# Kernel tuning notes

Hardware: AMD Instinct MI355X
Metric: run time of the kernel (lower is better)

The kernel has to match this reference:

```python
"""Hybrid bidirectional encoder layer with parallel head groups (Hymba-style).

One layer = pre-RMSNorm -> one combined input projection whose columns are split
between (A) multi-head latent attention (low-rank q / kv latents, decoupled shared
rotary key, per-head QK RMSNorm, bidirectional softmax over all positions) and
(B) FNet Fourier mixing (real part of the orthonormal 2-D DFT over positions x
channels for each of 4 channel groups). Group outputs are RMS-normalised, concatenated
and sent through one output projection into the residual stream. Then pre-RMSNorm ->
PEER product-key retrieval of single-neuron experts (8 heads, top-16).

Inputs:  x_prompt (BATCH, SEQ, D_MODEL), x_sample (DEC_BATCH, DEC_SEQ, D_MODEL), weights.
Outputs: (y_prompt (BATCH, SEQ, D_MODEL), y_sample (DEC_BATCH, DEC_SEQ, D_MODEL)).
"""
import jax, jax.numpy as jnp
from jax import lax

D_MODEL = 1024
BATCH = 2
SEQ = 8192
DEPTH = 1
DEC_BATCH = 8
DEC_SEQ = 4096

N_HEADS = 8
QK_NOPE = 64
QK_ROPE = 32
QK_HEAD = QK_NOPE + QK_ROPE
V_HEAD = 64
Q_LORA = 384
KV_LORA = 256
ATTN_W = N_HEADS * V_HEAD
ROPE_THETA = 10000.0
Q_BLOCK = 128
FNET_W = D_MODEL - ATTN_W
FNET_GROUPS = 4
FNET_CH = FNET_W // FNET_GROUPS
IN_W = Q_LORA + KV_LORA + QK_ROPE + FNET_W
PEER_HEADS = 8
PEER_NKEYS = 128
PEER_EXPERTS = PEER_NKEYS * PEER_NKEYS
PEER_DKEY = 256
PEER_HALF = PEER_DKEY // 2
PEER_TOPK = 16
PEER_CHUNK = 128
EPS = 1e-6


def _rmsnorm(x, g):
    xf = x.astype(jnp.float32)
    y = xf * lax.rsqrt(jnp.mean(xf * xf, axis=-1, keepdims=True) + EPS)
    return (y * g.astype(jnp.float32)).astype(x.dtype)


def _rope(x, pos):
    half = QK_ROPE // 2
    freqs = 1.0 / (ROPE_THETA ** (jnp.arange(half, dtype=jnp.float32) / half))
    ang = pos[:, None] * freqs[None, :]
    cos = jnp.cos(ang)[None, :, None, :]
    sin = jnp.sin(ang)[None, :, None, :]
    xf = x.astype(jnp.float32)
    x1, x2 = xf[..., :half], xf[..., half:]
    return jnp.concatenate([x1 * cos - x2 * sin, x2 * cos + x1 * sin], axis=-1).astype(x.dtype)


def _mla(c_q, c_kv, k_r, q_lat_g, w_uq, kv_lat_g, w_ukv, q_head_g, k_head_g):
    B, S, _ = c_q.shape
    q = (_rmsnorm(c_q, q_lat_g) @ w_uq).reshape(B, S, N_HEADS, QK_HEAD)
    kv = (_rmsnorm(c_kv, kv_lat_g) @ w_ukv).reshape(B, S, N_HEADS, QK_NOPE + V_HEAD)
    k_nope, v = kv[..., :QK_NOPE], kv[..., QK_NOPE:]
    k = jnp.concatenate([k_nope, jnp.broadcast_to(k_r[:, :, None, :], (B, S, N_HEADS, QK_ROPE))], axis=-1)
    q = _rmsnorm(q, q_head_g)
    k = _rmsnorm(k, k_head_g)
    pos = jnp.arange(S, dtype=jnp.float32)
    q = jnp.concatenate([q[..., :QK_NOPE], _rope(q[..., QK_NOPE:], pos)], axis=-1)
    k = jnp.concatenate([k[..., :QK_NOPE], _rope(k[..., QK_NOPE:], pos)], axis=-1)
    nb = S // Q_BLOCK
    qb = q.reshape(B, nb, Q_BLOCK, N_HEADS, QK_HEAD).transpose(1, 0, 2, 3, 4)
    scale = QK_HEAD ** -0.5

    def block(qi):
        s = jnp.einsum('bqhd,bkhd->bhqk', qi, k).astype(jnp.float32) * scale
        p = jax.nn.softmax(s, axis=-1).astype(v.dtype)
        return jnp.einsum('bhqk,bkhd->bqhd', p, v)

    o = lax.map(block, qb)
    return o.transpose(1, 0, 2, 3, 4).reshape(B, S, ATTN_W)


def _fnet(f):
    B, S, _ = f.shape
    z = f.reshape(B, S, FNET_GROUPS, FNET_CH).astype(jnp.float32)
    y = jnp.fft.fft2(z, axes=(1, 3), norm='ortho').real
    return y.reshape(B, S, FNET_W).astype(f.dtype)


def _peer(h, w_pq, sub_keys, u, v):
    B, S, D = h.shape
    T = B * S
    t = h.reshape(T, D)
    q = (t @ w_pq).reshape(T, PEER_HEADS, 2, PEER_HALF)
    s = jnp.einsum('thcd,hcnd->thcn', q, sub_keys)
    sv, si = lax.top_k(s, PEER_TOPK)
    cand = (sv[:, :, 0, :, None] + sv[:, :, 1, None, :]).reshape(T, PEER_HEADS, PEER_TOPK * PEER_TOPK)
    cs, ci = lax.top_k(cand, PEER_TOPK)
    i1 = jnp.take_along_axis(si[:, :, 0, :], ci // PEER_TOPK, axis=-1)
    i2 = jnp.take_along_axis(si[:, :, 1, :], ci % PEER_TOPK, axis=-1)
    idx = (i1 * PEER_NKEYS + i2).reshape(T, PEER_HEADS * PEER_TOPK)
    g = jax.nn.softmax(cs.astype(jnp.float32), axis=-1).astype(h.dtype).reshape(T, PEER_HEADS * PEER_TOPK)
    nc = T // PEER_CHUNK
    tc = t.reshape(nc, PEER_CHUNK, D)
    ic = idx.reshape(nc, PEER_CHUNK, PEER_HEADS * PEER_TOPK)
    gc = g.reshape(nc, PEER_CHUNK, PEER_HEADS * PEER_TOPK)

    def retrieve(args):
        xt, it, gt = args
        a = jnp.einsum('td,tkd->tk', xt, u[it])
        a = jax.nn.gelu(a) * gt
        return jnp.einsum('tk,tkd->td', a, v[it])

    out = lax.map(retrieve, (tc, ic, gc))
    return out.reshape(B, S, D)


def _layer(x, attn_norm_g, w_in, q_lat_g, w_uq, kv_lat_g, w_ukv, q_head_g, k_head_g,
           attn_out_g, fnet_out_g, w_out, ffn_norm_g, peer_w_q, peer_sub_keys, peer_u, peer_v):
    h = _rmsnorm(x, attn_norm_g)
    p = h @ w_in
    o0 = Q_LORA
    o1 = o0 + KV_LORA
    o2 = o1 + QK_ROPE
    c_q, c_kv, k_r, f = p[..., :o0], p[..., o0:o1], p[..., o1:o2], p[..., o2:]
    a = _mla(c_q, c_kv, k_r, q_lat_g, w_uq, kv_lat_g, w_ukv, q_head_g, k_head_g)
    fm = _fnet(f)
    mixed = jnp.concatenate([_rmsnorm(a, attn_out_g), _rmsnorm(fm, fnet_out_g)], axis=-1)
    x = x + mixed @ w_out
    x = x + _peer(_rmsnorm(x, ffn_norm_g), peer_w_q, peer_sub_keys, peer_u, peer_v)
    return x


def _trunk(x, attn_norm_g, w_in, q_lat_g, w_uq, kv_lat_g, w_ukv, q_head_g, k_head_g,
           attn_out_g, fnet_out_g, w_out, ffn_norm_g, peer_w_q, peer_sub_keys, peer_u, peer_v):
    for l in range(DEPTH):
        x = _layer(x, attn_norm_g[l], w_in[l], q_lat_g[l], w_uq[l], kv_lat_g[l], w_ukv[l],
                   q_head_g[l], k_head_g[l], attn_out_g[l], fnet_out_g[l], w_out[l],
                   ffn_norm_g[l], peer_w_q[l], peer_sub_keys[l], peer_u[l], peer_v[l])
    return x


def setup_inputs(seed: int = 0) -> dict:
    key = jax.random.key(seed)
    ks = jax.random.split(key, 20)
    f32 = jnp.float32

    def nrm(k, shape, std):
        return jax.random.normal(k, shape, f32) * std

    def gain(k, n):
        return 1.0 + 0.02 * jax.random.normal(k, (DEPTH, n), f32)

    return {
        'x_prompt': jax.random.normal(ks[0], (BATCH, SEQ, D_MODEL), f32),
        'x_sample': jax.random.normal(ks[1], (DEC_BATCH, DEC_SEQ, D_MODEL), f32),
        'attn_norm_g': gain(ks[2], D_MODEL),
        'w_in': nrm(ks[3], (DEPTH, D_MODEL, IN_W), D_MODEL ** -0.5),
        'q_lat_g': gain(ks[4], Q_LORA),
        'w_uq': nrm(ks[5], (DEPTH, Q_LORA, N_HEADS * QK_HEAD), Q_LORA ** -0.5),
        'kv_lat_g': gain(ks[6], KV_LORA),
        'w_ukv': nrm(ks[7], (DEPTH, KV_LORA, N_HEADS * (QK_NOPE + V_HEAD)), KV_LORA ** -0.5),
        'q_head_g': gain(ks[8], QK_HEAD),
        'k_head_g': gain(ks[9], QK_HEAD),
        'attn_out_g': gain(ks[10], ATTN_W),
        'fnet_out_g': gain(ks[11], FNET_W),
        'w_out': nrm(ks[12], (DEPTH, D_MODEL, D_MODEL), D_MODEL ** -0.5),
        'ffn_norm_g': gain(ks[13], D_MODEL),
        'peer_w_q': nrm(ks[14], (DEPTH, D_MODEL, PEER_HEADS * PEER_DKEY), D_MODEL ** -0.5),
        'peer_sub_keys': nrm(ks[15], (DEPTH, PEER_HEADS, 2, PEER_NKEYS, PEER_HALF), PEER_HALF ** -0.5),
        'peer_u': nrm(ks[16], (DEPTH, PEER_EXPERTS, D_MODEL), D_MODEL ** -0.5),
        'peer_v': nrm(ks[17], (DEPTH, PEER_EXPERTS, D_MODEL), (PEER_HEADS * PEER_TOPK) ** -0.5),
    }


def reference(x_prompt, x_sample, attn_norm_g, w_in, q_lat_g, w_uq, kv_lat_g, w_ukv, q_head_g,
              k_head_g, attn_out_g, fnet_out_g, w_out, ffn_norm_g, peer_w_q, peer_sub_keys,
              peer_u, peer_v):
    y_prompt = _trunk(x_prompt, attn_norm_g, w_in, q_lat_g, w_uq, kv_lat_g, w_ukv, q_head_g,
                      k_head_g, attn_out_g, fnet_out_g, w_out, ffn_norm_g, peer_w_q,
                      peer_sub_keys, peer_u, peer_v)
    y_sample = _trunk(x_sample, attn_norm_g, w_in, q_lat_g, w_uq, kv_lat_g, w_ukv, q_head_g,
                      k_head_g, attn_out_g, fnet_out_g, w_out, ffn_norm_g, peer_w_q,
                      peer_sub_keys, peer_u, peer_v)
    return (y_prompt, y_sample)
```

## Files before the change

### kernel.hip

```cpp
#include <hip/hip_runtime.h>
#include <hip/hip_cooperative_groups.h>
#include <stdint.h>
#include <cstdio>
namespace cg = cooperative_groups;

#ifndef MK_COOP
#define MK_COOP 1
#endif

typedef unsigned short u16;
using bf16x8 = __attribute__((ext_vector_type(8))) short;
using f32x16 = __attribute__((ext_vector_type(16))) float;
using f32x4 = __attribute__((ext_vector_type(4))) float;
using f32x2 = __attribute__((ext_vector_type(2))) float;
using u32x4 = __attribute__((ext_vector_type(4))) unsigned;
using u32x2 = __attribute__((ext_vector_type(2))) unsigned;
typedef __bf16 bf2_t __attribute__((ext_vector_type(2)));

#define DI __device__ __forceinline__
#define MFMA(a, b, c) __builtin_amdgcn_mfma_f32_32x32x16_bf16((a), (b), (c), 0, 0, 0)

constexpr int T_TOK = 49152;
constexpr int TP = 16384;
constexpr float EPS = 1e-6f;
constexpr int NTHR = 256;
constexpr int LDS_BYTES = 65536 + 2048;
constexpr int GBUF = 32768;
constexpr float USCALE = 512.f, VSCALE = 256.f;

struct Params {
  const float *x0, *x1, *attn_norm_g, *w_in, *q_lat_g, *w_uq, *kv_lat_g, *w_ukv, *q_head_g, *k_head_g,
      *attn_out_g, *fnet_out_g, *w_out, *ffn_norm_g, *peer_w_q, *peer_sub_keys, *peer_u, *peer_v;
  float* out;
  u16 *WinT, *WuqT, *WukvT, *WoutT, *WpqT, *SK, *Wc, *WA64, *WA32, *WB;
  float *ropec, *ropes, *rstd1, *SSP, *SSA, *SSF, *SS2, *KR;
  u16 *Xb, *CQ, *CKV, *F, *Z1, *Vt, *Q1, *K1, *Qn, *Kn, *G1, *MIX, *X2b, *Qp;
  unsigned char *U8, *V8;
  int* IDX;
  float* G;
  unsigned* bar;
  float* misc;
};

DI unsigned cvtpk(float lo, float hi) {
  f32x2 v = {lo, hi};
  bf2_t b = __builtin_convertvector(v, bf2_t);
  return __builtin_bit_cast(unsigned, b);
}
DI u16 f2bf(float x) { return (u16)(cvtpk(x, 0.f) & 0xffffu); }
DI float bflo(unsigned w) { return __uint_as_float(w << 16); }
DI float bfhi(unsigned w) { return __uint_as_float(w & 0xffff0000u); }
DI int crow(int i, int h) { return (i & 3) + 8 * (i >> 2) + 4 * h; }
DI float red32(float v) {
  v += __shfl_xor(v, 1); v += __shfl_xor(v, 2); v += __shfl_xor(v, 4); v += __shfl_xor(v, 8); v += __shfl_xor(v, 16);
  return v;
}
DI float wave_sum(float v) { v = red32(v); v += __shfl_xor(v, 32); return v; }
DI const float* xrow(const Params& p, int t) {
  return t < TP ? p.x0 + (size_t)t * 1024 : p.x1 + (size_t)(t - TP) * 1024;
}
DI void tok2seq(int t, int& q, int& S, int& tb) {
  if (t < TP) { q = t >> 13; S = 8192; tb = q << 13; }
  else { int u = (t - TP) >> 12; q = 2 + u; S = 4096; tb = TP + (u << 12); }
}
DI int vblock() { return (blockIdx.x & 7) * (gridDim.x >> 3) + (blockIdx.x >> 3); }
DI float fdot2(unsigned a, unsigned b, float c) {
  return __builtin_amdgcn_fdot2_f32_bf16(__builtin_bit_cast(bf2_t, a), __builtin_bit_cast(bf2_t, b), c, false);
}

DI int swz(int row, int c) { return row * 128 + ((c ^ ((row >> 1) & 7)) << 4); }

template <bool BATCH = false, class AF, class BF>
DI void gemm_mainloop(f32x16 (&acc)[2][2], char* smem, AF arow, BF brow, int k0, int k1) {
  const int tid = threadIdx.x, lane = tid & 63, wave = tid >> 6;
  const int wm = wave >> 1, wn = wave & 1, r = lane & 31, h = lane >> 5;
  const int lrow = tid >> 3, lc = tid & 7;
  const u16* ap[4]; const u16* bp[4];
#pragma unroll
  for (int i = 0; i < 4; ++i) { ap[i] = arow(lrow + 32 * i) + lc * 8; bp[i] = brow(lrow + 32 * i) + lc * 8; }
  u32x4 ra0[4], rb0[4], ra1[4], rb1[4];
#pragma unroll
  for (int i = 0; i < 4; ++i) { ra0[i] = *(const u32x4*)(ap[i] + k0); rb0[i] = *(const u32x4*)(bp[i] + k0); }
#pragma unroll
  for (int i = 0; i < 4; ++i) {
    *(u32x4*)(smem + swz(lrow + 32 * i, lc)) = ra0[i];
    *(u32x4*)(smem + 16384 + swz(lrow + 32 * i, lc)) = rb0[i];
  }
  if (k0 + 64 < k1) {
#pragma unroll
    for (int i = 0; i < 4; ++i) { ra0[i] = *(const u32x4*)(ap[i] + k0 + 64); rb0[i] = *(const u32x4*)(bp[i] + k0 + 64); }
  }
  __syncthreads();
  int cur = 0;
  auto step = [&](int k, u32x4 (&xa)[4], u32x4 (&xb)[4], u32x4 (&ya)[4], u32x4 (&yb)[4]) {
    if (k + 128 < k1) {
#pragma unroll
      for (int i = 0; i < 4; ++i) { ya[i] = *(const u32x4*)(ap[i] + k + 128); yb[i] = *(const u32x4*)(bp[i] + k + 128); }
    }
    __builtin_amdgcn_sched_barrier(0);
    const char* As = smem + cur * GBUF;
    const char* Bs = As + 16384;
    if (BATCH) {
      bf16x8 af[4][2], bfr[4][2];
#pragma unroll
      for (int ks = 0; ks < 4; ++ks) {
#pragma unroll
        for (int mi = 0; mi < 2; ++mi) af[ks][mi] = *(const bf16x8*)(As + swz(wm * 64 + mi * 32 + r, ks * 2 + h));
#pragma unroll
        for (int ni = 0; ni < 2; ++ni) bfr[ks][ni] = *(const bf16x8*)(Bs + swz(wn * 64 + ni * 32 + r, ks * 2 + h));
      }
      __builtin_amdgcn_sched_barrier(0);
#pragma unroll
      for (int ks = 0; ks < 4; ++ks)
#pragma unroll
        for (int mi = 0; mi < 2; ++mi)
#pragma unroll
          for (int ni = 0; ni < 2; ++ni) acc[mi][ni] = MFMA(af[ks][mi], bfr[ks][ni], acc[mi][ni]);
    } else {
#pragma unroll
      for (int ks = 0; ks < 4; ++ks) {
        bf16x8 af[2], bfr[2];
#pragma unroll
        for (int mi = 0; mi < 2; ++mi) af[mi] = *(const bf16x8*)(As + swz(wm * 64 + mi * 32 + r, ks * 2 + h));
#pragma unroll
        for (int ni = 0; ni < 2; ++ni) bfr[ni] = *(const bf16x8*)(Bs + swz(wn * 64 + ni * 32 + r, ks * 2 + h));
#pragma unroll
        for (int mi = 0; mi < 2; ++mi)
#pragma unroll
          for (int ni = 0; ni < 2; ++ni) acc[mi][ni] = MFMA(af[mi], bfr[ni], acc[mi][ni]);
      }
    }
    __builtin_amdgcn_sched_barrier(0);
    if (k + 64 < k1) {
      char* An = smem + (cur ^ 1) * GBUF;
#pragma unroll
      for (int i = 0; i < 4; ++i) {
        *(u32x4*)(An + swz(lrow + 32 * i, lc)) = xa[i];
        *(u32x4*)(An + 16384 + swz(lrow + 32 * i, lc)) = xb[i];
      }
    }
    __syncthreads();
    cur ^= 1;
  };
#pragma unroll 1
  for (int k = k0; k < k1; k += 128) {
    step(k, ra0, rb0, ra1, rb1);
    if (k + 64 < k1) step(k + 64, ra1, rb1, ra0, rb0);
  }
}
DI void zero_acc(f32x16 (&acc)[2][2]) {
#pragma unroll
  for (int a = 0; a < 2; ++a)
#pragma unroll
    for (int b = 0; b < 2; ++b)
#pragma unroll
      for (int i = 0; i < 16; ++i) acc[a][b][i] = 0.f;
}
#define WAVE_COORDS                                                        \
  const int tid = threadIdx.x, lane = tid & 63, wave = tid >> 6;           \
  const int wm = wave >> 1, wn = wave & 1, r = lane & 31, h = lane >> 5;   \
  (void)wm; (void)wn; (void)r; (void)h; (void)lane;

constexpr int SROW = 272;
template <bool SCALE>
DI void stage_bf16_t(char* smem, f32x16 (&acc)[2][2], const float* rs, int wm, int wn, int r, int h) {
  char* base = smem + (wm * 64 + 4 * h) * SROW + (wn * 64 + r) * 2;
  const float* rb = rs + wm * 64 + 4 * h;
#pragma unroll
  for (int mi = 0; mi < 2; ++mi)
#pragma unroll
    for (int i = 0; i < 16; ++i) {
      const int ro = mi * 32 + (i & 3) + 8 * (i >> 2);
      const float sc = SCALE ? rb[ro] : 1.f;
#pragma unroll
      for (int ni = 0; ni < 2; ++ni)
        *(u16*)(base + ro * SROW + ni * 64) = f2bf(acc[mi][ni][i] * sc);
    }
}
DI void stage_bf16(char* smem, f32x16 (&acc)[2][2], const float* rs, int wm, int wn, int r, int h, int) {
  if (rs) stage_bf16_t<true>(smem, acc, rs, wm, wn, r, h); else stage_bf16_t<false>(smem, acc, rs, wm, wn, r, h);
}
DI float sumsq8(const u32x4& v) {
  float ss = 0.f;
#pragma unroll
  for (int j = 0; j < 4; ++j) { const float a = bflo(v[j]), b = bfhi(v[j]); ss += a * a + b * b; }
  return ss;
}

#define WAVE_COORDS_L                                                      \
  int tid = threadIdx.x; asm volatile("" : "+v"(tid));                     \
  const int lane = tid & 63, wave = tid >> 6;                              \
  const int wm = wave >> 1, wn = wave & 1, r = lane & 31, h = lane >> 5;   \
  (void)wm; (void)wn; (void)r; (void)h; (void)lane;

template <int MODE>
DI void transpose_w(u16* dst, const float* src, const float* g0, const float* g1, int N, int K, int Nsrc, int gt, int gs) {
  const int items = N * (K >> 3);
  for (int id = gt; id < items; id += gs) {
    const int kc = id / N, n = id - kc * N;
    int col = n; bool valid = true;
    if (MODE == 1) {
      if (n < 640) col = n; else if (n < 1152) col = n + 32; else if (n < 1184) col = 640 + n - 1152; else valid = false;
    }
    float v[8];
#pragma unroll
    for (int j = 0; j < 8; ++j) {
      const int k = kc * 8 + j;
      const float g = (MODE == 2 && k >= 512) ? g1[k - 512] : g0[k];
      v[j] = valid ? src[(size_t)k * Nsrc + col] * g : 0.f;
    }
    u32x4 o = {cvtpk(v[0], v[1]), cvtpk(v[2], v[3]), cvtpk(v[4], v[5]), cvtpk(v[6], v[7])};
    *(u32x4*)(dst + (size_t)n * K + kc * 8) = o;
  }
}

DI void phase0(const Params& p) {
  const int gt = blockIdx.x * NTHR + threadIdx.x, gs = gridDim.x * NTHR;
  if (gt == 0) {
    float mq = 0.f, mk = 0.f;
    for (int d = 0; d < 96; ++d) { mq = fmaxf(mq, fabsf(p.q_head_g[d])); mk = fmaxf(mk, fabsf(p.k_head_g[d])); }
    p.misc[0] = 96.f * mq * mk * (0.10206207261596575f * 1.4426950408889634f) * 1.02f;
  }
  const int lane = threadIdx.x & 63, gw = gt >> 6, nw = gs >> 6;
  for (int t = gw; t < T_TOK; t += nw) {
    const float* xr = xrow(p, t);
    f32x4 v[4]; float ss = 0.f;
#pragma unroll
    for (int i = 0; i < 4; ++i) {
      v[i] = *(const f32x4*)(xr + i * 256 + lane * 4);
      ss += v[i][0] * v[i][0] + v[i][1] * v[i][1] + v[i][2] * v[i][2] + v[i][3] * v[i][3];
    }
    ss = wave_sum(ss);
#pragma unroll
    for (int i = 0; i < 4; ++i) {
      u32x2 o = {cvtpk(v[i][0], v[i][1]), cvtpk(v[i][2], v[i][3])};
      *(u32x2*)(p.Xb + (size_t)t * 1024 + i * 256 + lane * 4) = o;
    }
    if (lane == 0) p.rstd1[t] = rsqrtf(ss * (1.f / 1024.f) + EPS);
  }
  transpose_w<1>(p.WinT, p.w_in, p.attn_norm_g, nullptr, 1280, 1024, 1184, gt, gs);
  transpose_w<0>(p.WuqT, p.w_uq, p.q_lat_g, nullptr, 768, 384, 768, gt, gs);
  transpose_w<0>(p.WukvT, p.w_ukv, p.kv_lat_g, nullptr, 1024, 256, 1024, gt, gs);
  transpose_w<2>(p.WoutT, p.w_out, p.attn_out_g, p.fnet_out_g, 1024, 1024, 1024, gt, gs);
  transpose_w<0>(p.WpqT, p.peer_w_q, p.ffn_norm_g, nullptr, 2048, 1024, 2048, gt, gs);
  for (int id = gt; id < 262144 / 4; id += gs) {
    f32x4 v = *(const f32x4*)(p.peer_sub_keys + (size_t)id * 4);
    u32x2 o = {cvtpk(v[0], v[1]), cvtpk(v[2], v[3])};
    *(u32x2*)(p.SK + (size_t)id * 4) = o;
  }
  for (int id = gt; id < 256 * 128; id += gs) {
    const int n = id >> 7, c = id & 127, pp = n >> 7, m = n & 127;
    const float fr = (float)((m * c) & 127) * (1.f / 128.f);
    const float val = (pp == 0 ? __builtin_amdgcn_cosf(fr) : -__builtin_amdgcn_sinf(fr)) * 0.08838834764831845f;
    p.Wc[id] = f2bf(val);
  }
  for (int id = gt; id < 128 * 128; id += gs) {
    const int n = id >> 7, k = id & 127;
    const int k1 = (n >> 6) * 32 + (n & 31), pq = (n >> 5) & 1, pp = k >> 6, s1 = k & 63;
    const float fr = (float)((s1 * k1) & 63) * (1.f / 64.f);
    const float c = __builtin_amdgcn_cosf(fr), s = __builtin_amdgcn_sinf(fr);
    const float val = (pq == 0 ? (pp == 0 ? c : s) : (pp == 0 ? -s : c)) * 0.125f;
    p.WA64[id] = f2bf(val);
  }
  for (int id = gt; id < 128 * 64; id += gs) {
    const int n = id >> 6, k = id & 63;
    const int k1 = n & 31, pq = (n >> 5) & 1, pp = k >> 5, s1 = k & 31;
    const float fr = (float)((s1 * k1) & 31) * (1.f / 32.f);
    const float c = __builtin_amdgcn_cosf(fr), s = __builtin_amdgcn_sinf(fr);
    float val = (pq == 0 ? (pp == 0 ? c : s) : (pp == 0 ? -s : c)) * 0.17677669529663687f;
    if (n >= 64) val = 0.f;
    p.WA32[id] = f2bf(val);
  }
  for (int id = gt; id < 128 * 256; id += gs) {
    const int k2 = id >> 8, k = id & 255, pq = k >> 7, s2 = k & 127;
    const float fr = (float)((s2 * k2) & 127) * (1.f / 128.f);
    const float val = (pq == 0 ? __builtin_amdgcn_cosf(fr) : __builtin_amdgcn_sinf(fr)) * 0.08838834764831845f;
    p.WB[id] = f2bf(val);
  }
  for (int id = gt; id < 8192 * 16; id += gs) {
    const int pos = id >> 4, j = id & 15;
    const float freq = exp2f(-(float)j * (13.287712379549449f / 16.f));
    const double rev = (double)pos * (double)freq * 0.15915494309189535;
    const float fr = (float)(rev - floor(rev));
    p.ropec[id] = __builtin_amdgcn_cosf(fr);
    p.ropes[id] = __builtin_amdgcn_sinf(fr);
  }
}

DI void phase1(const Params& p, char* smem) {
    float* rs = (float*)(smem + 65536);
  const int G = gridDim.x;
  for (int tile = vblock(); tile < 384 * 10; tile += G) {
    WAVE_COORDS_L
    const int mt = tile / 10, nt = tile - mt * 10, m0 = mt * 128, n0 = nt * 128;
    __syncthreads();
    if (tid < 128) rs[tid] = p.rstd1[m0 + tid];
    f32x16 acc[2][2]; zero_acc(acc);
    const u16* A = p.Xb + (size_t)m0 * 1024; const u16* B = p.WinT + (size_t)n0 * 1024;
    gemm_mainloop<true>(acc, smem, [&](int rr) { return A + (size_t)rr * 1024; }, [&](int rr) { return B + (size_t)rr * 1024; }, 0, 1024);
    if (nt == 9) {
      if (wn == 0) {
#pragma unroll
        for (int mi = 0; mi < 2; ++mi)
#pragma unroll
          for (int i = 0; i < 16; ++i) {
            const int ro = mi * 32 + (i & 3) + 8 * (i >> 2);
            p.KR[(size_t)(m0 + wm * 64 + 4 * h + ro) * 32 + r] = acc[mi][0][i] * rs[wm * 64 + 4 * h + ro];
          }
      }
    } else {
      stage_bf16_t<true>(smem, acc, rs, wm, wn, r, h);
      __syncthreads();
      u16* dbase; int dstride, cbase;
      if (nt < 3) { dbase = p.CQ; dstride = 384; cbase = n0; }
      else if (nt < 5) { dbase = p.CKV; dstride = 256; cbase = n0 - 384; }
      else { dbase = p.F; dstride = 512; cbase = n0 - 640; }
#pragma unroll
      for (int j = 0; j < 8; ++j) {
        const int id = tid + 256 * j, row = id >> 4, cc = id & 15;
        const u32x4 v = *(const u32x4*)(smem + row * SROW + cc * 16);
        *(u32x4*)(dbase + (size_t)(m0 + row) * dstride + cbase + cc * 8) = v;
        if (nt < 5) {
          float ss = sumsq8(v);
          ss += __shfl_xor(ss, 1); ss += __shfl_xor(ss, 2); ss += __shfl_xor(ss, 4); ss += __shfl_xor(ss, 8);
          if (cc == 0) p.SSP[(size_t)(m0 + row) * 10 + nt * 2] = ss;
        }
      }
    }
  }
// ... 485 lines not shown
        for (int s = 0; s < 2; ++s) vf[s] = *(const bf16x8*)(Vs + (dt * 32 + r) * VSTR2 + (t2 * 2 + s) * 32 + h * 16);
#pragma unroll
        for (int s = 0; s < 2; ++s) {
          o[0][dt] = MFMA(vf[s], pf[0][s], o[0][dt]);
          o[1][dt] = MFMA(vf[s], pf[1][s], o[1][dt]);
        }
      }
    }
    __builtin_amdgcn_sched_barrier(0);
    if (nxt) put(smem + (cur ^ 1) * ABUF2);
    __syncthreads();
    cur ^= 1;
  }
#pragma unroll
  for (int g = 0; g < 2; ++g) {
    const float lsum = swapsum32(lrun[g]);
    const float inv = 1.f / lsum;
    const int qrow = qrow0 + 32 * g;
    float ss = 0.f;
    u16* dst = p.MIX + (size_t)(tb + qrow) * 1024 + hh * 64;
#pragma unroll
    for (int dt = 0; dt < 2; ++dt)
#pragma unroll
      for (int g4 = 0; g4 < 4; ++g4) {
        float v[4];
#pragma unroll
        for (int jj = 0; jj < 4; ++jj) { v[jj] = o[g][dt][4 * g4 + jj] * inv; ss += v[jj] * v[jj]; }
        u32x2 ov = {cvtpk(v[0], v[1]), cvtpk(v[2], v[3])};
        *(u32x2*)(dst + dt * 32 + 8 * g4 + 4 * h) = ov;
      }
    ss = swapsum32(ss);
    if (h == 0) p.SSA[(size_t)(tb + qrow) * 8 + hh] = ss;
  }
}

DI void phase4(const Params& p, char* smem) {
    const int G = gridDim.x;
  if (p.misc[0] > 64.f) { for (int a = vblock(); a < 1536; a += G) attn_tile2<true>(p, smem, a); }
  else { for (int a = vblock(); a < 1536; a += G) attn_tile2<false>(p, smem, a); }
  for (int tile = vblock(); tile < 1536; tile += G) {
    WAVE_COORDS_L
    int q, g, k1, S1, tb;
    if (tile < 512) { q = tile >> 8; g = (tile >> 6) & 3; k1 = tile & 63; S1 = 64; tb = q << 13; }
    else { const int b = tile - 512; q = 2 + (b >> 7); g = (b >> 5) & 3; k1 = b & 31; S1 = 32; tb = TP + ((q - 2) << 12); }
    f32x16 acc[2][2]; zero_acc(acc);
    const u16* A = p.G1 + (size_t)tb * 1024 + ((size_t)(g * 128) * S1 + k1) * 256;
    const u16* B = p.WB;
    const int rstride = S1 * 256;
    gemm_mainloop(acc, smem, [&](int rr) { return A + (size_t)rr * rstride; }, [&](int rr) { return B + (size_t)rr * 256; }, 0, 256);
#pragma unroll
    for (int ni = 0; ni < 2; ++ni) {
      const int k2 = wn * 64 + ni * 32 + r;
      const size_t tok = (size_t)(tb + k1 + S1 * k2);
      float ss = 0.f;
#pragma unroll
      for (int mi = 0; mi < 2; ++mi)
#pragma unroll
        for (int g4 = 0; g4 < 4; ++g4) {
          const int m = wm * 64 + mi * 32 + 8 * g4 + 4 * h;
          float v[4];
#pragma unroll
          for (int j = 0; j < 4; ++j) { v[j] = acc[mi][ni][4 * g4 + j]; ss += v[j] * v[j]; }
          u32x2 ov = {cvtpk(v[0], v[1]), cvtpk(v[2], v[3])};
          *(u32x2*)(p.MIX + tok * 1024 + 512 + g * 128 + m) = ov;
        }
      ss += __shfl_xor(ss, 32);
      if (h == 0) p.SSF[tok * 8 + g * 2 + wm] = ss;
    }
  }
}

DI void phase5(const Params& p, char* smem) {
    float* rs = (float*)(smem + 65536);
  const int G = gridDim.x;
  for (int tile = vblock(); tile < 384 * 8; tile += G) {
    WAVE_COORDS_L
    const int mt = tile >> 3, nt = tile & 7, m0 = mt * 128, n0 = nt * 128;
    __syncthreads();
    if (tid < 128) {
      const float* sa = p.SSA + (size_t)(m0 + tid) * 8; const float* sf = p.SSF + (size_t)(m0 + tid) * 8;
      const float ra = rsqrtf((sa[0] + sa[1] + sa[2] + sa[3] + sa[4] + sa[5] + sa[6] + sa[7]) * (1.f / 512.f) + EPS);
      const float rf = rsqrtf((sf[0] + sf[1] + sf[2] + sf[3] + sf[4] + sf[5] + sf[6] + sf[7]) * (1.f / 512.f) + EPS);
      rs[tid] = ra / rf; rs[128 + tid] = rf;
    }
    f32x16 acc[2][2]; zero_acc(acc);
    const u16* A = p.MIX + (size_t)m0 * 1024; const u16* B = p.WoutT + (size_t)n0 * 1024;
    auto af = [&](int rr) { return A + (size_t)rr * 1024; };
    auto bfn = [&](int rr) { return B + (size_t)rr * 1024; };
    gemm_mainloop<true>(acc, smem, af, bfn, 0, 512);
    {
      const float* rb = rs + wm * 64 + 4 * h;
#pragma unroll
      for (int mi = 0; mi < 2; ++mi)
#pragma unroll
        for (int i = 0; i < 16; ++i) {
          const float sc = rb[mi * 32 + (i & 3) + 8 * (i >> 2)];
          acc[mi][0][i] *= sc; acc[mi][1][i] *= sc;
        }
    }
    gemm_mainloop<true>(acc, smem, af, bfn, 512, 1024);
    {
      const float* rb = rs + 128 + wm * 64 + 4 * h;
      char* sb = smem + (wm * 64 + 4 * h) * 512 + (wn * 64 + r) * 4;
#pragma unroll
      for (int mi = 0; mi < 2; ++mi)
#pragma unroll
        for (int i = 0; i < 16; ++i) {
          const int ro = mi * 32 + (i & 3) + 8 * (i >> 2);
          const float sc = rb[ro];
#pragma unroll
          for (int ni = 0; ni < 2; ++ni) *(float*)(sb + ro * 512 + ni * 128) = acc[mi][ni][i] * sc;
        }
    }
    __syncthreads();
#pragma unroll 4
    for (int j = 0; j < 16; ++j) {
      const int id = tid + 256 * j, row = id >> 5, cc = id & 31;
      const int t = m0 + row, col = n0 + cc * 4;
      f32x4 v = *(const f32x4*)(smem + row * 512 + cc * 16);
      const f32x4 xv = *(const f32x4*)(xrow(p, t) + col);
      v[0] += xv[0]; v[1] += xv[1]; v[2] += xv[2]; v[3] += xv[3];
      *(f32x4*)(p.out + (size_t)t * 1024 + col) = v;
      u32x2 ob = {cvtpk(v[0], v[1]), cvtpk(v[2], v[3])};
      *(u32x2*)(p.X2b + (size_t)t * 1024 + col) = ob;
      float ss = v[0] * v[0] + v[1] * v[1] + v[2] * v[2] + v[3] * v[3];
      ss = red32(ss);
      if (cc == 0) p.SS2[(size_t)t * 16 + nt] = ss;
    }
  }
  const int gt = blockIdx.x * NTHR + threadIdx.x, gs = gridDim.x * NTHR;
  for (int id = gt; id < 16384 * 1024 / 16; id += gs) {
    const int d = (id & 63) * 16;
    u32x4 ou, ov;
#pragma unroll
    for (int k = 0; k < 4; ++k) {
      const f32x4 a = *(const f32x4*)(p.peer_u + (size_t)id * 16 + k * 4);
      const f32x4 g = *(const f32x4*)(p.ffn_norm_g + d + k * 4);
      const f32x4 b = *(const f32x4*)(p.peer_v + (size_t)id * 16 + k * 4);
      float u0 = fminf(fmaxf(a[0] * g[0] * USCALE, -448.f), 448.f), u1 = fminf(fmaxf(a[1] * g[1] * USCALE, -448.f), 448.f);
      float u2 = fminf(fmaxf(a[2] * g[2] * USCALE, -448.f), 448.f), u3 = fminf(fmaxf(a[3] * g[3] * USCALE, -448.f), 448.f);
      float v0 = fminf(fmaxf(b[0] * VSCALE, -448.f), 448.f), v1 = fminf(fmaxf(b[1] * VSCALE, -448.f), 448.f);
      float v2 = fminf(fmaxf(b[2] * VSCALE, -448.f), 448.f), v3 = fminf(fmaxf(b[3] * VSCALE, -448.f), 448.f);
      int pu = __builtin_amdgcn_cvt_pk_fp8_f32(u0, u1, 0, false); pu = __builtin_amdgcn_cvt_pk_fp8_f32(u2, u3, pu, true);
      int pv = __builtin_amdgcn_cvt_pk_fp8_f32(v0, v1, 0, false); pv = __builtin_amdgcn_cvt_pk_fp8_f32(v2, v3, pv, true);
      ou[k] = (unsigned)pu; ov[k] = (unsigned)pv;
    }
    {
      const int e = id >> 6, ch = id & 63;
      const size_t o = ((size_t)(ch >> 3) * 16384 + e) * 128 + (ch & 7) * 16;
      *(u32x4*)(p.U8 + o) = ou;
      *(u32x4*)(p.V8 + o) = ov;
    }
  }
}

DI void phase6(const Params& p, char* smem) {
    const int G = gridDim.x;
  for (int tile = vblock(); tile < 384 * 16; tile += G) {
    WAVE_COORDS_L
    const int mt = tile >> 4, nt = tile & 15, m0 = mt * 128, n0 = nt * 128;
    f32x16 acc[2][2]; zero_acc(acc);
    __syncthreads();
    const u16* A = p.X2b + (size_t)m0 * 1024; const u16* B = p.WpqT + (size_t)n0 * 1024;
    gemm_mainloop<true>(acc, smem, [&](int rr) { return A + (size_t)rr * 1024; }, [&](int rr) { return B + (size_t)rr * 1024; }, 0, 1024);
    stage_bf16_t<false>(smem, acc, nullptr, wm, wn, r, h);
    __syncthreads();
#pragma unroll
    for (int j = 0; j < 8; ++j) {
      const int id = tid + 256 * j, row = id >> 4, cc = id & 15;
      *(u32x4*)(p.Qp + (size_t)(m0 + row) * 2048 + n0 + cc * 8) = *(const u32x4*)(smem + row * SROW + cc * 16);
    }
  }
}

DI void ins16(float (&top)[16], float x) {
#pragma unroll
  for (int j = 0; j < 16; ++j) { const float hi = fmaxf(top[j], x); x = fminf(top[j], x); top[j] = hi; }
}
DI float mask7(float x) { return __uint_as_float(__float_as_uint(x) & ~0x7Fu); }

#define CE16(a, b) { const float hi_ = fmaxf(a, b); b = fminf(a, b); a = hi_; }
DI void sort16_desc(float (&x)[16]) {
  CE16(x[0], x[1])
  CE16(x[3], x[2])
  CE16(x[4], x[5])
  CE16(x[7], x[6])
  CE16(x[8], x[9])
  CE16(x[11], x[10])
  CE16(x[12], x[13])
  CE16(x[15], x[14])
  CE16(x[0], x[2])
  CE16(x[1], x[3])
  CE16(x[6], x[4])
  CE16(x[7], x[5])
  CE16(x[8], x[10])
  CE16(x[9], x[11])
  CE16(x[14], x[12])
  CE16(x[15], x[13])
  CE16(x[0], x[1])
  CE16(x[2], x[3])
  CE16(x[5], x[4])
  CE16(x[7], x[6])
  CE16(x[8], x[9])
  CE16(x[10], x[11])
  CE16(x[13], x[12])
  CE16(x[15], x[14])
  CE16(x[0], x[4])
  CE16(x[1], x[5])
  CE16(x[2], x[6])
  CE16(x[3], x[7])
  CE16(x[12], x[8])
  CE16(x[13], x[9])
  CE16(x[14], x[10])
  CE16(x[15], x[11])
  CE16(x[0], x[2])
  CE16(x[1], x[3])
  CE16(x[4], x[6])
  CE16(x[5], x[7])
  CE16(x[10], x[8])
  CE16(x[11], x[9])
  CE16(x[14], x[12])
  CE16(x[15], x[13])
  CE16(x[0], x[1])
  CE16(x[2], x[3])
  CE16(x[4], x[5])
  CE16(x[6], x[7])
  CE16(x[9], x[8])
  CE16(x[11], x[10])
  CE16(x[13], x[12])
  CE16(x[15], x[14])
  CE16(x[0], x[8])
  CE16(x[1], x[9])
  CE16(x[2], x[10])
  CE16(x[3], x[11])
  CE16(x[4], x[12])
  CE16(x[5], x[13])
  CE16(x[6], x[14])
  CE16(x[7], x[15])
  CE16(x[0], x[4])
  CE16(x[1], x[5])
  CE16(x[2], x[6])
  CE16(x[3], x[7])
  CE16(x[8], x[12])
  CE16(x[9], x[13])
  CE16(x[10], x[14])
  CE16(x[11], x[15])
  CE16(x[0], x[2])
  CE16(x[1], x[3])
  CE16(x[4], x[6])
  CE16(x[5], x[7])
  CE16(x[8], x[10])
  CE16(x[9], x[11])
  CE16(x[12], x[14])
  CE16(x[13], x[15])
  CE16(x[0], x[1])
  CE16(x[2], x[3])
  CE16(x[4], x[5])
  CE16(x[6], x[7])
  CE16(x[8], x[9])
  CE16(x[10], x[11])
  CE16(x[12], x[13])
  CE16(x[14], x[15])
}
DI void bmerge16_desc(float (&x)[16]) {
  CE16(x[0], x[8])
  CE16(x[1], x[9])
  CE16(x[2], x[10])
  CE16(x[3], x[11])
  CE16(x[4], x[12])
  CE16(x[5], x[13])
  CE16(x[6], x[14])
  CE16(x[7], x[15])
  CE16(x[0], x[4])
  CE16(x[1], x[5])
  CE16(x[2], x[6])
  CE16(x[3], x[7])
  CE16(x[8], x[12])
  CE16(x[9], x[13])
  CE16(x[10], x[14])
  CE16(x[11], x[15])
  CE16(x[0], x[2])
  CE16(x[1], x[3])
  CE16(x[4], x[6])
  CE16(x[5], x[7])
  CE16(x[8], x[10])
  CE16(x[9], x[11])
  CE16(x[12], x[14])
  CE16(x[13], x[15])
  CE16(x[0], x[1])
  CE16(x[2], x[3])
  CE16(x[4], x[5])
  CE16(x[6], x[7])
  CE16(x[8], x[9])
  CE16(x[10], x[11])
  CE16(x[12], x[13])
  CE16(x[14], x[15])
}
DI void top16_merge(float (&A)[16], const float (&B)[16]) {
#pragma unroll
  for (int i = 0; i < 16; ++i) A[i] = fmaxf(A[i], B[15 - i]);
  bmerge16_desc(A);
}

DI void score_top16(const Params& p, int t, int hh, int c, int r, int h, float (&top)[16]) {
  f32x16 acc[4];
#pragma unroll
  for (int n = 0; n < 4; ++n)
#pragma unroll
    for (int i = 0; i < 16; ++i) acc[n][i] = 0.f;
  const u16* qp = p.Qp + (size_t)t * 2048 + (hh * 2 + c) * 128 + h * 8;
  const u16* sk = p.SK + ((size_t)(hh * 2 + c) * 128 + r) * 128 + h * 8;
  bf16x8 bq[8];
#pragma unroll
  for (int ks = 0; ks < 8; ++ks) bq[ks] = *(const bf16x8*)(qp + ks * 16);
#pragma unroll
  for (int n = 0; n < 4; ++n) {
    bf16x8 fa[8];
#pragma unroll
    for (int ks = 0; ks < 8; ++ks) fa[ks] = *(const bf16x8*)(sk + n * 4096 + ks * 16);
    __builtin_amdgcn_sched_barrier(0);
#pragma unroll
    for (int ks = 0; ks < 8; ++ks) acc[n] = MFMA(fa[ks], bq[ks], acc[n]);
    __builtin_amdgcn_sched_barrier(0);
  }
  float k1[16], k2[16], k3[16];
#pragma unroll
  for (int i = 0; i < 16; ++i) {
    const unsigned ci = (unsigned)crow(i, h);
    top[i] = __uint_as_float((__float_as_uint(acc[0][i]) & ~0x7Fu) | ci);
    k1[i] = __uint_as_float((__float_as_uint(acc[1][i]) & ~0x7Fu) | (32u + ci));
    k2[i] = __uint_as_float((__float_as_uint(acc[2][i]) & ~0x7Fu) | (64u + ci));
    k3[i] = __uint_as_float((__float_as_uint(acc[3][i]) & ~0x7Fu) | (96u + ci));
  }
  sort16_desc(top); sort16_desc(k1); sort16_desc(k2); sort16_desc(k3);
  top16_merge(top, k1); top16_merge(k2, k3); top16_merge(top, k2);
  float oth[16];
#pragma unroll
  for (int j = 0; j < 16; ++j) oth[j] = __shfl_xor(top[j], 32);
  top16_merge(top, oth);
}

DI void phase7(const Params& p, char* smem) {
  WAVE_COORDS
  const int G = gridDim.x;
  volatile unsigned* lw = (volatile unsigned*)(smem + wave * 1024);
  volatile unsigned char* lb = (volatile unsigned char*)(smem + wave * 1024);
  const float NEG_INF = __uint_as_float(0xFF800000u);
  for (int task = vblock() * 4 + wave; task < 1536 * 8; task += G * 4) {
    const int hh = task & 7, tok0 = (task >> 3) * 32;
    const int t = tok0 + r;
    float L0[16], L1[16];
    score_top16(p, t, hh, 0, r, h, L0);
    score_top16(p, t, hh, 1, r, h, L1);
    float ct[16], cb[16];
    {
      float ck[50];
    ck[0] = __uint_as_float((__float_as_uint(mask7(L0[0]) + mask7(L1[0])) & ~0xFFu) | 0u);
    ck[1] = __uint_as_float((__float_as_uint(mask7(L0[0]) + mask7(L1[1])) & ~0xFFu) | 1u);
    ck[2] = __uint_as_float((__float_as_uint(mask7(L0[0]) + mask7(L1[2])) & ~0xFFu) | 2u);
    ck[3] = __uint_as_float((__float_as_uint(mask7(L0[0]) + mask7(L1[3])) & ~0xFFu) | 3u);
    ck[4] = __uint_as_float((__float_as_uint(mask7(L0[0]) + mask7(L1[4])) & ~0xFFu) | 4u);
    ck[5] = __uint_as_float((__float_as_uint(mask7(L0[0]) + mask7(L1[5])) & ~0xFFu) | 5u);
    ck[6] = __uint_as_float((__float_as_uint(mask7(L0[0]) + mask7(L1[6])) & ~0xFFu) | 6u);
    ck[7] = __uint_as_float((__float_as_uint(mask7(L0[0]) + mask7(L1[7])) & ~0xFFu) | 7u);
    ck[8] = __uint_as_float((__float_as_uint(mask7(L0[0]) + mask7(L1[8])) & ~0xFFu) | 8u);
    ck[9] = __uint_as_float((__float_as_uint(mask7(L0[0]) + mask7(L1[9])) & ~0xFFu) | 9u);
    ck[10] = __uint_as_float((__float_as_uint(mask7(L0[0]) + mask7(L1[10])) & ~0xFFu) | 10u);
    ck[11] = __uint_as_float((__float_as_uint(mask7(L0[0]) + mask7(L1[11])) & ~0xFFu) | 11u);
    ck[12] = __uint_as_float((__float_as_uint(mask7(L0[0]) + mask7(L1[12])) & ~0xFFu) | 12u);
    ck[13] = __uint_as_float((__float_as_uint(mask7(L0[0]) + mask7(L1[13])) & ~0xFFu) | 13u);
    ck[14] = __uint_as_float((__float_as_uint(mask7(L0[0]) + mask7(L1[14])) & ~0xFFu) | 14u);
    ck[15] = __uint_as_float((__float_as_uint(mask7(L0[0]) + mask7(L1[15])) & ~0xFFu) | 15u);
    ck[16] = __uint_as_float((__float_as_uint(mask7(L0[1]) + mask7(L1[0])) & ~0xFFu) | 16u);
    ck[17] = __uint_as_float((__float_as_uint(mask7(L0[1]) + mask7(L1[1])) & ~0xFFu) | 17u);
    ck[18] = __uint_as_float((__float_as_uint(mask7(L0[1]) + mask7(L1[2])) & ~0xFFu) | 18u);
    ck[19] = __uint_as_float((__float_as_uint(mask7(L0[1]) + mask7(L1[3])) & ~0xFFu) | 19u);
    ck[20] = __uint_as_float((__float_as_uint(mask7(L0[1]) + mask7(L1[4])) & ~0xFFu) | 20u);
    ck[21] = __uint_as_float((__float_as_uint(mask7(L0[1]) + mask7(L1[5])) & ~0xFFu) | 21u);
    ck[22] = __uint_as_float((__float_as_uint(mask7(L0[1]) + mask7(L1[6])) & ~0xFFu) | 22u);
    ck[23] = __uint_as_float((__float_as_uint(mask7(L0[1]) + mask7(L1[7])) & ~0xFFu) | 23u);
    ck[24] = __uint_as_float((__float_as_uint(mask7(L0[2]) + mask7(L1[0])) & ~0xFFu) | 32u);
    ck[25] = __uint_as_float((__float_as_uint(mask7(L0[2]) + mask7(L1[1])) & ~0xFFu) | 33u);
    ck[26] = __uint_as_float((__float_as_uint(mask7(L0[2]) + mask7(L1[2])) & ~0xFFu) | 34u);
    ck[27] = __uint_as_float((__float_as_uint(mask7(L0[2]) + mask7(L1[3])) & ~0xFFu) | 35u);
    ck[28] = __uint_as_float((__float_as_uint(mask7(L0[2]) + mask7(L1[4])) & ~0xFFu) | 36u);
    ck[29] = __uint_as_float((__float_as_uint(mask7(L0[3]) + mask7(L1[0])) & ~0xFFu) | 48u);
    ck[30] = __uint_as_float((__float_as_uint(mask7(L0[3]) + mask7(L1[1])) & ~0xFFu) | 49u);
    ck[31] = __uint_as_float((__float_as_uint(mask7(L0[3]) + mask7(L1[2])) & ~0xFFu) | 50u);
    ck[32] = __uint_as_float((__float_as_uint(mask7(L0[3]) + mask7(L1[3])) & ~0xFFu) | 51u);
    ck[33] = __uint_as_float((__float_as_uint(mask7(L0[4]) + mask7(L1[0])) & ~0xFFu) | 64u);
    ck[34] = __uint_as_float((__float_as_uint(mask7(L0[4]) + mask7(L1[1])) & ~0xFFu) | 65u);
    ck[35] = __uint_as_float((__float_as_uint(mask7(L0[4]) + mask7(L1[2])) & ~0xFFu) | 66u);
    ck[36] = __uint_as_float((__float_as_uint(mask7(L0[5]) + mask7(L1[0])) & ~0xFFu) | 80u);
    ck[37] = __uint_as_float((__float_as_uint(mask7(L0[5]) + mask7(L1[1])) & ~0xFFu) | 81u);
    ck[38] = __uint_as_float((__float_as_uint(mask7(L0[6]) + mask7(L1[0])) & ~0xFFu) | 96u);
    ck[39] = __uint_as_float((__float_as_uint(mask7(L0[6]) + mask7(L1[1])) & ~0xFFu) | 97u);
    ck[40] = __uint_as_float((__float_as_uint(mask7(L0[7]) + mask7(L1[0])) & ~0xFFu) | 112u);
    ck[41] = __uint_as_float((__float_as_uint(mask7(L0[7]) + mask7(L1[1])) & ~0xFFu) | 113u);
    ck[42] = __uint_as_float((__float_as_uint(mask7(L0[8]) + mask7(L1[0])) & ~0xFFu) | 128u);
    ck[43] = __uint_as_float((__float_as_uint(mask7(L0[9]) + mask7(L1[0])) & ~0xFFu) | 144u);
    ck[44] = __uint_as_float((__float_as_uint(mask7(L0[10]) + mask7(L1[0])) & ~0xFFu) | 160u);
    ck[45] = __uint_as_float((__float_as_uint(mask7(L0[11]) + mask7(L1[0])) & ~0xFFu) | 176u);
    ck[46] = __uint_as_float((__float_as_uint(mask7(L0[12]) + mask7(L1[0])) & ~0xFFu) | 192u);
    ck[47] = __uint_as_float((__float_as_uint(mask7(L0[13]) + mask7(L1[0])) & ~0xFFu) | 208u);
    ck[48] = __uint_as_float((__float_as_uint(mask7(L0[14]) + mask7(L1[0])) & ~0xFFu) | 224u);
    ck[49] = __uint_as_float((__float_as_uint(mask7(L0[15]) + mask7(L1[0])) & ~0xFFu) | 240u);
      const float NINF = __uint_as_float(0xFF800000u);
#pragma unroll
      for (int q = 0; q < 25; ++q) {
        float a_ = ck[q], b_ = ck[25 + q];
        asm volatile("" : "+v"(a_), "+v"(b_));
        const float m = h ? b_ : a_;
        if (q < 16) ct[q] = m; else cb[q - 16] = m;
      }
#pragma unroll
      for (int q = 9; q < 16; ++q) cb[q] = NINF;
      sort16_desc(ct); sort16_desc(cb);
      top16_merge(ct, cb);
#pragma unroll
      for (int q = 0; q < 16; ++q) cb[q] = __shfl_xor(ct[q], 32);
      top16_merge(ct, cb);
    }
    if (h == 0) {
#pragma unroll
      for (int w = 0; w < 4; ++w) {
        unsigned v = 0, v2 = 0;
#pragma unroll
        for (int b = 0; b < 4; ++b) {
          v |= (__float_as_uint(L0[w * 4 + b]) & 0x7Fu) << (8 * b);
          v2 |= (__float_as_uint(L1[w * 4 + b]) & 0x7Fu) << (8 * b);
        }
        lw[r * 8 + w] = v;
        lw[r * 8 + 4 + w] = v2;
      }
    }
    __builtin_amdgcn_wave_barrier();
    const float* s2 = p.SS2 + (size_t)t * 16;
    float ssum = 0.f;
#pragma unroll
    for (int j = 0; j < 8; ++j) ssum += s2[j];
    const float r2 = rsqrtf(ssum * (1.f / 1024.f) + EPS);
    float gv[16];
    const float v0 = __uint_as_float(__float_as_uint(ct[0]) & ~0xFFu) * r2;
    float esum = 0.f;
#pragma unroll
    for (int j = 0; j < 16; ++j) {
      const float vj = __uint_as_float(__float_as_uint(ct[j]) & ~0xFFu) * r2;
      gv[j] = __builtin_amdgcn_exp2f((vj - v0) * 1.4426950408889634f);
      esum += gv[j];
    }
    const float einv = 1.f / esum;
    u32x4 oi[2]; f32x4 og[2];
#pragma unroll
    for (int jj = 0; jj < 8; ++jj) {
      float ka = ct[jj], kb = ct[8 + jj], ga = gv[jj], gb = gv[8 + jj];
      asm volatile("" : "+v"(ka), "+v"(kb), "+v"(ga), "+v"(gb));
      const float key = h ? kb : ka;
      const float g = (h ? gb : ga) * einv;
      const unsigned code = __float_as_uint(key) & 0xFFu;
      const unsigned i1 = lb[r * 32 + (code >> 4)], i2 = lb[r * 32 + 16 + (code & 15)];
      oi[jj >> 2][jj & 3] = i1 * 128 + i2;
      og[jj >> 2][jj & 3] = g;
    }
    int* ip = p.IDX + (size_t)t * 128 + hh * 16 + h * 8;
    float* gp = p.G + (size_t)t * 128 + hh * 16 + h * 8;
    *(u32x4*)ip = oi[0]; *(u32x4*)(ip + 4) = oi[1];
    *(f32x4*)gp = og[0]; *(f32x4*)(gp + 4) = og[1];
    __builtin_amdgcn_wave_barrier();
  }
}

DI float gelu_tanh(float x) {
  const float u = 0.7978845608028654f * (x + 0.044715f * x * x * x);
  const float e = __builtin_amdgcn_exp2f(u * 2.8853900817779268f);
  const float th = 1.f - 2.f * __builtin_amdgcn_rcpf(e + 1.f);
  return 0.5f * x * (1.f + th);
}
DI float dot16_fp8(const u32x4& w, const u32x4& xa, const u32x4& xb) {
  float acc = 0.f;
#pragma unroll
  for (int k = 0; k < 4; ++k) {
    const bf2_t b0 = __builtin_amdgcn_cvt_scalef32_pk_bf16_fp8(w[k], 1.0f, false);
    const bf2_t b1 = __builtin_amdgcn_cvt_scalef32_pk_bf16_fp8(w[k], 1.0f, true);
    const unsigned x0 = (k < 2) ? xa[2 * k] : xb[2 * k - 4], x1 = (k < 2) ? xa[2 * k + 1] : xb[2 * k - 3];
    acc = __builtin_amdgcn_fdot2_f32_bf16(b0, __builtin_bit_cast(bf2_t, x0), acc, false);
    acc = __builtin_amdgcn_fdot2_f32_bf16(b1, __builtin_bit_cast(bf2_t, x1), acc, false);
  }
  return acc;
}

template <int CTRL>
DI float dppf(float x) { return __uint_as_float(__builtin_amdgcn_update_dpp(0u, __float_as_uint(x), CTRL, 0xF, 0xF, false)); }
DI float swap32sum(float a, float b) {
  auto rr = __builtin_amdgcn_permlane32_swap(__float_as_uint(a), __float_as_uint(b), false, false);
  return __uint_as_float(rr[0]) + __uint_as_float(rr[1]);
}
DI float swap16sum(float a, float b) {
  auto rr = __builtin_amdgcn_permlane16_swap(__float_as_uint(a), __float_as_uint(b), false, false);
  return __uint_as_float(rr[0]) + __uint_as_float(rr[1]);
}
struct P8Buf { u32x4 w[16]; u32x4 xa, xb; };

DI void p8_load_idx(const Params& p, int t, int j, u32x4 (&ix)[4]) {
  const int* ip = p.IDX + (size_t)t * 128 + j * 16;
#pragma unroll
  for (int q = 0; q < 4; ++q) ix[q] = *(const u32x4*)(ip + q * 4);
}
DI void p8_load_rows(const unsigned char* tab, int s, int cc, const u32x4 (&ix)[4], u32x4 (&w)[16]) {
  const unsigned char* base = tab + (size_t)s * (16384 * 128) + cc * 16;
#pragma unroll
  for (int i = 0; i < 16; ++i) w[i] = *(const u32x4*)(base + (size_t)ix[i >> 2][i & 3] * 128);
}

DI void phase8(const Params& p, char* smem, const int tbase) {
  WAVE_COORDS
  const int G = gridDim.x;
  const int gw = vblock() * 4 + wave, NW = G * 4;
  const int j = lane >> 3, cc = lane & 7;
  const bool b0 = lane & 1, b1 = lane & 2, b2 = lane & 4, b3 = lane & 8, b4 = lane & 16, b5 = lane & 32;
  f32x2* part = (f32x2*)(smem + wave * 12288) + lane;
  const float* coefl = (const float*)(smem + wave * 12288);
  const int ntok_all = (T_TOK - gw + NW - 1) / NW;
  const int ntok = min(24, ntok_all - tbase);
  const int gw0 = gw + tbase * NW;
  if (ntok <= 0) return;
  for (int s = 0; s < 8; ++s) {
    u32x4 ixA[4], ixB[4];
    u32x4 wA[16], wB[16];
    u32x4 xaA, xbA, xaB, xbB;
    auto issue = [&](int i, u32x4 (&ix)[4], u32x4 (&w)[16], u32x4& xa, u32x4& xb) {
      const int t = gw0 + i * NW;
      const u16* xr = p.X2b + (size_t)t * 1024 + s * 128 + cc * 16;
      xa = *(const u32x4*)xr; xb = *(const u32x4*)(xr + 8);
      p8_load_rows(p.U8, s, cc, ix, w);
    };
    auto compute = [&](int i, u32x4 (&w)[16], u32x4& xa, u32x4& xb) {
      float d[16];
#pragma unroll
      for (int q = 0; q < 16; ++q) d[q] = dot16_fp8(w[q], xa, xb);
      float v8[8], v4[4], v2[2];
#pragma unroll
      for (int m = 0; m < 8; ++m) { const float mine = b2 ? d[m + 8] : d[m], send = b2 ? d[m] : d[m + 8]; v8[m] = mine + dppf<0x141>(send); }
#pragma unroll
      for (int m = 0; m < 4; ++m) { const float mine = b1 ? v8[m + 4] : v8[m], send = b1 ? v8[m] : v8[m + 4]; v4[m] = mine + dppf<0x4E>(send); }
#pragma unroll
      for (int m = 0; m < 2; ++m) { const float mine = b0 ? v4[m + 2] : v4[m], send = b0 ? v4[m] : v4[m + 2]; v2[m] = mine + dppf<0xB1>(send); }
      f32x2 acc = {v2[0], v2[1]};
      if (s > 0) { const f32x2 o = part[i * 64]; acc[0] += o[0]; acc[1] += o[1]; }
      part[i * 64] = acc;
    };
    p8_load_idx(p, gw0, j, ixA);
    issue(0, ixA, wA, xaA, xbA);
    if (ntok > 1) p8_load_idx(p, gw0 + NW, j, ixB);
#pragma unroll 1
    for (int i = 0; i < ntok; i += 2) {
      if (i + 1 < ntok) issue(i + 1, ixB, wB, xaB, xbB);
      if (i + 2 < ntok) p8_load_idx(p, gw0 + (i + 2) * NW, j, ixA);
      __builtin_amdgcn_sched_barrier(0);
      compute(i, wA, xaA, xbA);
      __builtin_amdgcn_sched_barrier(0);
      if (i + 1 < ntok) {
        if (i + 2 < ntok) issue(i + 2, ixA, wA, xaA, xbA);
        if (i + 3 < ntok) p8_load_idx(p, gw0 + (i + 3) * NW, j, ixB);
        __builtin_amdgcn_sched_barrier(0);
        compute(i + 1, wB, xaB, xbB);
        __builtin_amdgcn_sched_barrier(0);
      }
    }
  }
  for (int i = 0; i < ntok; ++i) {
    const int t = gw0 + i * NW;
    const float* s2 = p.SS2 + (size_t)t * 16;
    float ssum = 0.f;
#pragma unroll
    for (int q = 0; q < 8; ++q) ssum += s2[q];
    const float r2 = rsqrtf(ssum * (1.f / 1024.f) + EPS) * (1.f / USCALE);
    const f32x2 g = *(const f32x2*)(p.G + (size_t)t * 128 + lane * 2);
    f32x2 a = part[i * 64];
    a[0] = gelu_tanh(a[0] * r2) * g[0] * (1.f / VSCALE);
    a[1] = gelu_tanh(a[1] * r2) * g[1] * (1.f / VSCALE);
    part[i * 64] = a;
  }
  asm volatile("" ::: "memory");
  __builtin_amdgcn_wave_barrier();
  for (int s = 0; s < 8; ++s) {
    u32x4 ixA[4], ixB[4];
    u32x4 wA[16], wB[16];
    auto compute = [&](int i, u32x4 (&w)[16]) {
      const int t = gw0 + i * NW;
      const float* cp = coefl + i * 128 + j * 16;
      f32x4 cf[4];
#pragma unroll
      for (int q = 0; q < 4; ++q) cf[q] = *(const f32x4*)(cp + q * 4);
      f32x2 acc2[8];
#pragma unroll
      for (int e = 0; e < 8; ++e) acc2[e] = f32x2{0.f, 0.f};
#pragma unroll
      for (int q = 0; q < 16; ++q) {
        const float cq = cf[q >> 2][q & 3];
        const f32x2 c2 = {cq, cq};
#pragma unroll
        for (int k = 0; k < 4; ++k) {
          const f32x2 lo = __builtin_amdgcn_cvt_pk_f32_fp8((int)w[q][k], false);
          const f32x2 hi = __builtin_amdgcn_cvt_pk_f32_fp8((int)w[q][k], true);
          acc2[2 * k] = __builtin_elementwise_fma(lo, c2, acc2[2 * k]);
          acc2[2 * k + 1] = __builtin_elementwise_fma(hi, c2, acc2[2 * k + 1]);
        }
      }
      float acc[16];
#pragma unroll
      for (int e = 0; e < 8; ++e) { acc[2 * e] = acc2[e][0]; acc[2 * e + 1] = acc2[e][1]; }
      float v8[8], v4[4], v2[2];
#pragma unroll
      for (int m = 0; m < 8; ++m) v8[m] = swap32sum(acc[m], acc[m + 8]);
#pragma unroll
      for (int m = 0; m < 4; ++m) v4[m] = swap16sum(v8[m], v8[m + 4]);
#pragma unroll
      for (int m = 0; m < 2; ++m) { const float mine = b3 ? v4[m + 2] : v4[m], send = b3 ? v4[m] : v4[m + 2]; v2[m] = mine + dppf<0x128>(send); }
      float* op = p.out + (size_t)t * 1024 + s * 128 + cc * 16 + 2 * j;
      f32x2 o = *(f32x2*)op;
      o[0] += v2[0]; o[1] += v2[1];
      *(f32x2*)op = o;
    };
    p8_load_idx(p, gw0, j, ixA);
    p8_load_rows(p.V8, s, cc, ixA, wA);
    if (ntok > 1) p8_load_idx(p, gw0 + NW, j, ixB);
#pragma unroll 1
    for (int i = 0; i < ntok; i += 2) {
      if (i + 1 < ntok) p8_load_rows(p.V8, s, cc, ixB, wB);
      if (i + 2 < ntok) p8_load_idx(p, gw0 + (i + 2) * NW, j, ixA);
      __builtin_amdgcn_sched_barrier(0);
      compute(i, wA);
      __builtin_amdgcn_sched_barrier(0);
      if (i + 1 < ntok) {
        if (i + 2 < ntok) p8_load_rows(p.V8, s, cc, ixA, wA);
        if (i + 3 < ntok) p8_load_idx(p, gw0 + (i + 3) * NW, j, ixB);
        __builtin_amdgcn_sched_barrier(0);
        compute(i + 1, wB);
        __builtin_amdgcn_sched_barrier(0);
      }
    }
  }
  asm volatile("" ::: "memory");
  __builtin_amdgcn_wave_barrier();
}

extern __shared__ __attribute__((aligned(16))) char dyn_smem[];

DI void run_phase(const Params& p, int ph, char* smem) {
  switch (ph) {
    case 0: phase0(p); break;
    case 1: phase1(p, smem); break;
    case 2: phase2(p, smem); break;
    case 3: phase3(p, smem); break;
    case 4: phase4(p, smem); break;
    case 5: phase5(p, smem); break;
// ... 159 lines not shown
```

Before: 3.127 ms.

## Stage PEER sub-keys in swizzled LDS per head and pin heads to blocks

Phase 7 now gives each block a fixed PEER head (blockIdx & 7). It loads that head's two sub-key tables (64 KB bf16) into LDS once, using an XOR swizzle to avoid bank conflicts. score_top16 then reads keys from LDS instead of global memory, which cuts repeated global/L2 traffic for the sub-keys. The scratch area per wave moves past the staged keys, and the LDS allocation grows to fit. This assumes the grid size is a multiple of 8, and the larger LDS footprint may lower occupancy for the whole cooperative kernel.

```diff
diff --git a/kernel.hip b/kernel.hip
--- a/kernel.hip
+++ b/kernel.hip
@@ -24,7 +24,7 @@
 constexpr int TP = 16384;
 constexpr float EPS = 1e-6f;
 constexpr int NTHR = 256;
-constexpr int LDS_BYTES = 65536 + 2048;
+constexpr int LDS_BYTES = 65536 + 6144;
 constexpr int GBUF = 32768;
 constexpr float USCALE = 512.f, VSCALE = 256.f;
 
@@ -1116,14 +1116,15 @@
   bmerge16_desc(A);
 }
 
-DI void score_top16(const Params& p, int t, int hh, int c, int r, int h, float (&top)[16]) {
+DI void score_top16(const Params& p, const char* sklds, int t, int hh, int c, int r, int h, float (&top)[16]) {
   f32x16 acc[4];
 #pragma unroll
   for (int n = 0; n < 4; ++n)
 #pragma unroll
     for (int i = 0; i < 16; ++i) acc[n][i] = 0.f;
   const u16* qp = p.Qp + (size_t)t * 2048 + (hh * 2 + c) * 128 + h * 8;
-  const u16* sk = p.SK + ((size_t)(hh * 2 + c) * 128 + r) * 128 + h * 8;
+  const char* skb = sklds + c * 32768 + r * 256;
+  const int hx = h ^ (r & 15);
   bf16x8 bq[8];
 #pragma unroll
   for (int ks = 0; ks < 8; ++ks) bq[ks] = *(const bf16x8*)(qp + ks * 16);
@@ -1131,7 +1132,7 @@
   for (int n = 0; n < 4; ++n) {
     bf16x8 fa[8];
 #pragma unroll
-    for (int ks = 0; ks < 8; ++ks) fa[ks] = *(const bf16x8*)(sk + n * 4096 + ks * 16);
+    for (int ks = 0; ks < 8; ++ks) fa[ks] = *(const bf16x8*)(skb + n * 8192 + (((ks * 2) ^ hx) << 4));
     __builtin_amdgcn_sched_barrier(0);
 #pragma unroll
     for (int ks = 0; ks < 8; ++ks) acc[n] = MFMA(fa[ks], bq[ks], acc[n]);
@@ -1157,15 +1158,28 @@
 DI void phase7(const Params& p, char* smem) {
   WAVE_COORDS
   const int G = gridDim.x;
-  volatile unsigned* lw = (volatile unsigned*)(smem + wave * 1024);
-  volatile unsigned char* lb = (volatile unsigned char*)(smem + wave * 1024);
+  volatile unsigned* lw = (volatile unsigned*)(smem + 65536 + 2048 + wave * 1024);
+  volatile unsigned char* lb = (volatile unsigned char*)(smem + 65536 + 2048 + wave * 1024);
   const float NEG_INF = __uint_as_float(0xFF800000u);
-  for (int task = vblock() * 4 + wave; task < 1536 * 8; task += G * 4) {
-    const int hh = task & 7, tok0 = (task >> 3) * 32;
+  const int hh = blockIdx.x & 7, slot = blockIdx.x >> 3, nslot = G >> 3;
+  __syncthreads();
+  {
+    const u16* src = p.SK + (size_t)hh * 2 * 16384;
+#pragma unroll 2
+    for (int i = 0; i < 16; ++i) {
+      const int id = tid + 256 * i;
+      const int row = id >> 4, ch = id & 15;
+      const u32x4 v = *(const u32x4*)(src + (size_t)row * 128 + ch * 8);
+      *(u32x4*)(smem + row * 256 + ((ch ^ (row & 15)) << 4)) = v;
+    }
+  }
+  __syncthreads();
+  for (int grp = slot * 4 + wave; grp < 1536; grp += nslot * 4) {
+    const int tok0 = grp * 32;
     const int t = tok0 + r;
     float L0[16], L1[16];
-    score_top16(p, t, hh, 0, r, h, L0);
-    score_top16(p, t, hh, 1, r, h, L1);
+    score_top16(p, smem, t, hh, 0, r, h, L0);
+    score_top16(p, smem, t, hh, 1, r, h, L1);
     float ct[16], cb[16];
     {
       float ck[50];
```

Measured after the change: 3.083 ms. Within noise of the previous version (-1.4%).
